# Performance work log

Measured on AMD Instinct MI355X. Metric: run time of the kernel, lower is better.

The kernel has to match this reference:

```python
import jax, jax.numpy as jnp
from jax import lax

D_MODEL = 2048
BATCH = 4
SEQ = 4096
DEPTH = 1

MEM_LEN = 256
LN_EPS = 1e-5
GLA_HEADS = 4
GLA_DV = (D_MODEL // 2) // GLA_HEADS
GLA_DK = GLA_DV // 2
GLA_GATE_RANK = 16
GLA_TAU = 16.0
GLA_CHUNK = 64
DIL_HD = 128
DIL_HEADS = (D_MODEL // 2) // DIL_HD
DIL_PATTERNS = ((128, 1), (512, 4), (2048, 16))
ROPE_THETA = 500000.0
ROPE_DIMS = DIL_HD // 4
CA_HEADS = 4
CA_HD = D_MODEL // CA_HEADS
D_FF = 5504
CONV_W = 3
DEEPNORM_ALPHA = (2.0 * DEPTH) ** 0.25
DEEPNORM_BETA = (8.0 * DEPTH) ** -0.25
IN_WIDTHS = (GLA_HEADS * GLA_DK, GLA_HEADS * GLA_DK, GLA_HEADS * GLA_DV, GLA_HEADS * GLA_DV,
             GLA_GATE_RANK, DIL_HEADS * DIL_HD, DIL_HEADS * DIL_HD, DIL_HEADS * DIL_HD)
IN_COLS = sum(IN_WIDTHS)
MIX_WIDTH = GLA_HEADS * GLA_DV + DIL_HEADS * DIL_HD


def split_cols(h, widths):
    outs, start = [], 0
    for w in widths:
        outs.append(h[..., start:start + w])
        start += w
    return outs


def layer_norm(x, g, b):
    xf = x.astype(jnp.float32)
    mu = jnp.mean(xf, axis=-1, keepdims=True)
    var = jnp.mean(jnp.square(xf - mu), axis=-1, keepdims=True)
    y = (xf - mu) * lax.rsqrt(var + LN_EPS)
    return (y * g.astype(jnp.float32) + b.astype(jnp.float32)).astype(x.dtype)


def partial_rotary(t, cos, sin):
    half = ROPE_DIMS // 2
    t1 = t[..., :half].astype(jnp.float32)
    t2 = t[..., half:ROPE_DIMS].astype(jnp.float32)
    rot = jnp.concatenate([t1 * cos - t2 * sin, t2 * cos + t1 * sin], axis=-1)
    return jnp.concatenate([rot.astype(t.dtype), t[..., ROPE_DIMS:]], axis=-1)


def gla_chunked(q, k, v, log_g):
    B, S, H, dk = q.shape
    dv = v.shape[-1]
    C = GLA_CHUNK
    N = S // C

    def chunk(t):
        return t.astype(jnp.float32).reshape(B, N, C, H, -1).transpose(0, 3, 1, 2, 4)

    qc = chunk(q) * (dk ** -0.5)
    kc, vc, gc = chunk(k), chunk(v), chunk(log_g)
    b = lax.cumsum(gc, axis=3)
    b_last = b[:, :, :, -1:, :]
    q_in = qc * jnp.exp(b)
    k_in = kc * jnp.exp(-b)
    k_end = kc * jnp.exp(b_last - b)
    causal = jnp.tril(jnp.ones((C, C), dtype=bool))
    A = jnp.where(causal, jnp.einsum('bhnik,bhnjk->bhnij', q_in, k_in), 0.0)
    o = jnp.einsum('bhnij,bhnjv->bhniv', A, vc)
    dS = jnp.einsum('bhnjk,bhnjv->bhnkv', k_end, vc)
    decay = jnp.exp(b_last[:, :, :, 0, :])

    def step(state, inp):
        dec, ds = inp
        return dec[..., None] * state + ds, state

    _, s_before = lax.scan(step, jnp.zeros((B, H, dk, dv), jnp.float32),
                           (jnp.moveaxis(decay, 2, 0), jnp.moveaxis(dS, 2, 0)))
    s_before = jnp.moveaxis(s_before, 0, 2)
    o = o + jnp.einsum('bhnik,bhnkv->bhniv', q_in, s_before)
    return o.transpose(0, 2, 3, 1, 4).reshape(B, S, H, dv)


def dilated_branch(q, k, v, window, dilation):
    B, S, H, hd = q.shape
    L = S // dilation
    band = window // dilation
    nb = -(-L // band)
    Lp = nb * band

    def to_sub(t):
        t = t.reshape(B, L, dilation, H, hd).transpose(0, 2, 3, 1, 4)
        t = jnp.pad(t, ((0, 0), (0, 0), (0, 0), (0, Lp - L), (0, 0)))
        return t.reshape(B, dilation, H, nb, band, hd)

    def with_prev(t):
        prev = jnp.pad(t[:, :, :, :-1], ((0, 0), (0, 0), (0, 0), (1, 0), (0, 0), (0, 0)))
        return jnp.concatenate([prev, t], axis=4)

    qb = to_sub(q)
    kk = with_prev(to_sub(k))
    vv = with_prev(to_sub(v))
    s = jnp.einsum('bdhnqc,bdhnkc->bdhnqk', qb, kk).astype(jnp.float32)
    qi = jnp.arange(band)[:, None] + band
    kj = jnp.arange(2 * band)[None, :]
    diff = qi - kj
    blk = jnp.arange(nb)[:, None, None]
    mask = (diff >= 0) & (diff <= band) & ((blk > 0) | (kj >= band))
    s = jnp.where(mask, s, -jnp.inf)
    m = jnp.max(s, axis=-1, keepdims=True)
    p = jnp.exp(s - m)
    den = jnp.sum(p, axis=-1, keepdims=True)
    o = jnp.einsum('bdhnqk,bdhnkc->bdhnqc', p.astype(v.dtype), vv).astype(jnp.float32) / den
    lse = (m + jnp.log(den))[..., 0]
    o = o.reshape(B, dilation, H, Lp, hd)[:, :, :, :L].transpose(0, 3, 1, 2, 4).reshape(B, S, H, hd)
    lse = lse.reshape(B, dilation, H, Lp)[:, :, :, :L].transpose(0, 3, 1, 2).reshape(B, S, H)
    return o, lse


def dilated_attention(q, k, v):
    outs, lses = [], []
    for window, dilation in DIL_PATTERNS:
        o, lse = dilated_branch(q, k, v, window, dilation)
        outs.append(o)
        lses.append(lse)
    w = jax.nn.softmax(jnp.stack(lses, axis=0), axis=0)
    return jnp.sum(w[..., None] * jnp.stack(outs, axis=0), axis=0)


def causal_dwconv(u, w, b):
    S = u.shape[1]
    up = jnp.pad(u, ((0, 0), (CONV_W - 1, 0), (0, 0)))
    y = b + w[0] * up[:, 0:S]
    for i in range(1, CONV_W):
        y = y + w[i] * up[:, i:i + S]
    return y


def setup_inputs(seed: int = 0) -> dict:
    key = jax.random.key(seed)
    ks = jax.random.split(key, 24)
    f32 = jnp.float32
    nrm = lambda k, shape, std: jax.random.normal(k, shape, f32) * std
    beta = DEEPNORM_BETA
    x = jax.random.normal(ks[0], (BATCH, SEQ, D_MODEL), f32)
    mem = jax.random.normal(ks[1], (BATCH, MEM_LEN, D_MODEL), f32)
    offs = jax.random.randint(ks[2], (BATCH, 1), 0, 4096, dtype=jnp.int32)
    positions = offs + jnp.arange(SEQ, dtype=jnp.int32)[None, :]
    col_scale = jnp.concatenate([jnp.full((w,), beta if i in (2, 7) else 1.0, f32)
                                 for i, w in enumerate(IN_WIDTHS)])
    w_in = nrm(ks[3], (DEPTH, D_MODEL, IN_COLS), D_MODEL ** -0.5) * col_scale
    gla_gate_w2 = nrm(ks[4], (DEPTH, GLA_GATE_RANK, GLA_HEADS * GLA_DK), GLA_GATE_RANK ** -0.5)
    gla_gate_b = nrm(ks[5], (DEPTH, GLA_HEADS * GLA_DK), 0.01)
    gla_norm_g = 1.0 + nrm(ks[6], (DEPTH, GLA_HEADS * GLA_DV), 0.02)
    w_out = nrm(ks[7], (DEPTH, MIX_WIDTH, D_MODEL), MIX_WIDTH ** -0.5) * beta
    ln1_g = 1.0 + nrm(ks[8], (DEPTH, D_MODEL), 0.02)
    ln1_b = nrm(ks[9], (DEPTH, D_MODEL), 0.02)
    ca_wq = nrm(ks[10], (DEPTH, D_MODEL, D_MODEL), D_MODEL ** -0.5)
    kv_scale = jnp.concatenate([jnp.ones((D_MODEL,), f32), jnp.full((D_MODEL,), beta, f32)])
    ca_wkv = nrm(ks[11], (DEPTH, D_MODEL, 2 * D_MODEL), D_MODEL ** -0.5) * kv_scale
    ca_wo = nrm(ks[12], (DEPTH, D_MODEL, D_MODEL), D_MODEL ** -0.5) * beta
    ln2_g = 1.0 + nrm(ks[13], (DEPTH, D_MODEL), 0.02)
    ln2_b = nrm(ks[14], (DEPTH, D_MODEL), 0.02)
    ffn_w_in = nrm(ks[15], (DEPTH, D_MODEL, 2 * D_FF), D_MODEL ** -0.5) * beta
    ffn_conv_w = nrm(ks[16], (DEPTH, CONV_W, 2 * D_FF), CONV_W ** -0.5)
    ffn_conv_b = nrm(ks[17], (DEPTH, 2 * D_FF), 0.02)
    ffn_w_out = nrm(ks[18], (DEPTH, D_FF, D_MODEL), D_FF ** -0.5) * beta
    ln3_g = 1.0 + nrm(ks[19], (DEPTH, D_MODEL), 0.02)
    ln3_b = nrm(ks[20], (DEPTH, D_MODEL), 0.02)
    return {"x": x, "mem": mem, "positions": positions, "w_in": w_in,
            "gla_gate_w2": gla_gate_w2, "gla_gate_b": gla_gate_b, "gla_norm_g": gla_norm_g,
            "w_out": w_out, "ln1_g": ln1_g, "ln1_b": ln1_b,
            "ca_wq": ca_wq, "ca_wkv": ca_wkv, "ca_wo": ca_wo, "ln2_g": ln2_g, "ln2_b": ln2_b,
            "ffn_w_in": ffn_w_in, "ffn_conv_w": ffn_conv_w, "ffn_conv_b": ffn_conv_b,
            "ffn_w_out": ffn_w_out, "ln3_g": ln3_g, "ln3_b": ln3_b}


def reference(x, mem, positions, w_in, gla_gate_w2, gla_gate_b, gla_norm_g, w_out, ln1_g, ln1_b,
              ca_wq, ca_wkv, ca_wo, ln2_g, ln2_b, ffn_w_in, ffn_conv_w, ffn_conv_b, ffn_w_out,
              ln3_g, ln3_b):
    B, S, D = x.shape
    M = mem.shape[1]
    inv_freq = ROPE_THETA ** (-jnp.arange(0, ROPE_DIMS, 2, dtype=jnp.float32) / ROPE_DIMS)
    ang = positions.astype(jnp.float32)[..., None] * inv_freq
    cos = jnp.cos(ang)[:, :, None, :]
    sin = jnp.sin(ang)[:, :, None, :]

    for l in range(DEPTH):
        h = x @ w_in[l]
        qg, kg, vg, rg, glr, qd, kd, vd = split_cols(h, IN_WIDTHS)
        log_g = jax.nn.log_sigmoid((glr @ gla_gate_w2[l] + gla_gate_b[l]).astype(jnp.float32)) / GLA_TAU
        o_g = gla_chunked(qg.reshape(B, S, GLA_HEADS, GLA_DK), kg.reshape(B, S, GLA_HEADS, GLA_DK),
                          vg.reshape(B, S, GLA_HEADS, GLA_DV), log_g.reshape(B, S, GLA_HEADS, GLA_DK))
        mu = jnp.mean(o_g, axis=-1, keepdims=True)
        var = jnp.mean(jnp.square(o_g - mu), axis=-1, keepdims=True)
        o_g = ((o_g - mu) * lax.rsqrt(var + LN_EPS)).reshape(B, S, GLA_HEADS * GLA_DV)
        o_g = (o_g * gla_norm_g[l].astype(jnp.float32) * jax.nn.silu(rg.astype(jnp.float32))).astype(x.dtype)
        qd = partial_rotary(qd.reshape(B, S, DIL_HEADS, DIL_HD) * (DIL_HD ** -0.5), cos, sin)
        kd = partial_rotary(kd.reshape(B, S, DIL_HEADS, DIL_HD), cos, sin)
        o_d = dilated_attention(qd, kd, vd.reshape(B, S, DIL_HEADS, DIL_HD))
        o_d = o_d.reshape(B, S, DIL_HEADS * DIL_HD).astype(x.dtype)
        mix = jnp.concatenate([o_g, o_d], axis=-1) @ w_out[l]
        x = layer_norm(DEEPNORM_ALPHA * x + mix, ln1_g[l], ln1_b[l])

        q = (x @ ca_wq[l]).reshape(B, S, CA_HEADS, CA_HD)
        mk, mv = split_cols(mem @ ca_wkv[l], (D_MODEL, D_MODEL))
        mk = mk.reshape(B, M, CA_HEADS, CA_HD)
        mv = mv.reshape(B, M, CA_HEADS, CA_HD)
        s = jnp.einsum('bshc,bmhc->bhsm', q, mk).astype(jnp.float32) * (CA_HD ** -0.5)
        p = jax.nn.softmax(s, axis=-1).astype(mv.dtype)
        o_c = jnp.einsum('bhsm,bmhc->bshc', p, mv).reshape(B, S, D_MODEL)
        x = layer_norm(DEEPNORM_ALPHA * x + o_c @ ca_wo[l], ln2_g[l], ln2_b[l])

        u = causal_dwconv(x @ ffn_w_in[l], ffn_conv_w[l], ffn_conv_b[l])
        gate, up = split_cols(u, (D_FF, D_FF))
        f = (jax.nn.silu(gate) * up) @ ffn_w_out[l]
        x = layer_norm(DEEPNORM_ALPHA * x + f, ln3_g[l], ln3_b[l])
    return x
```

## Files before the change

### kernel.hip

```cpp
#include <hip/hip_runtime.h>
#include <hip/hip_cooperative_groups.h>
#include <cstdio>
namespace cg = cooperative_groups;

#ifndef ONE_LAUNCH
#define ONE_LAUNCH 1
#endif

#define LAS __attribute__((address_space(3)))
typedef unsigned short bf16_t;
typedef short bf16x8 __attribute__((ext_vector_type(8)));
typedef short s16x4 __attribute__((ext_vector_type(4)));
typedef float f32x4 __attribute__((ext_vector_type(4)));
typedef unsigned u32x4 __attribute__((ext_vector_type(4)));
typedef unsigned u32x2 __attribute__((ext_vector_type(2)));

constexpr int T_TOK = 16384, DM = 2048, SEQ = 4096, HC = 6144, DFF = 5504;
constexpr size_t MiB = 1ull << 20;
constexpr size_t OFF_B1 = 0;
constexpr size_t OFF_B2 = 64 * MiB;
constexpr size_t OFF_WIN = 128 * MiB, OFF_WOUT = 152 * MiB, OFF_WQ = 160 * MiB, OFF_WKV = 168 * MiB, OFF_WO = 184 * MiB;
constexpr size_t OFF_MEMB = 192 * MiB, OFF_MKV = 196 * MiB;
constexpr size_t OFF_LSE = 204 * MiB;
constexpr size_t OFF_CTR = 206 * MiB;
// ... 46 lines not shown
    const unsigned a1 = a0 + 4u * (unsigned)stride;
    s16x4 r0, r1;
    asm volatile("ds_read_b64_tr_b16 %0, %2\n\tds_read_b64_tr_b16 %1, %3\n\ts_waitcnt lgkmcnt(0)" : "=&v"(r0), "=&v"(r1) : "v"(a0), "v"(a1) : "memory");
    bf16x8 f; f[0] = r0[0]; f[1] = r0[1]; f[2] = r0[2]; f[3] = r0[3]; f[4] = r1[0]; f[5] = r1[1]; f[6] = r1[2]; f[7] = r1[3]; return f;
}
__device__ __forceinline__ void tr_frag4(unsigned a, unsigned b, bf16x8 (&f)[4]) {
    s16x4 x0, x1, x2, x3, y0, y1, y2, y3;
    asm volatile("ds_read_b64_tr_b16 %0, %8\n\tds_read_b64_tr_b16 %1, %8 offset:32\n\tds_read_b64_tr_b16 %2, %8 offset:64\n\tds_read_b64_tr_b16 %3, %8 offset:96\n\t"
                 "ds_read_b64_tr_b16 %4, %9\n\tds_read_b64_tr_b16 %5, %9 offset:32\n\tds_read_b64_tr_b16 %6, %9 offset:64\n\tds_read_b64_tr_b16 %7, %9 offset:96\n\t"
                 "s_waitcnt lgkmcnt(0)"
                 : "=&v"(x0), "=&v"(x1), "=&v"(x2), "=&v"(x3), "=&v"(y0), "=&v"(y1), "=&v"(y2), "=&v"(y3) : "v"(a), "v"(b) : "memory");
#define MK(F, X, Y) F[0] = X[0]; F[1] = X[1]; F[2] = X[2]; F[3] = X[3]; F[4] = Y[0]; F[5] = Y[1]; F[6] = Y[2]; F[7] = Y[3];
    MK(f[0], x0, y0) MK(f[1], x1, y1) MK(f[2], x2, y2) MK(f[3], x3, y3)
#undef MK
}

constexpr int BM = 256, BK = 64, HALF = 128, HTB = HALF * BK * 2, NXCD = 8, WGM = 8;
__device__ __forceinline__ int lds_byte(int r, int c) { const int st = (r >> 4) * 2 + (c >> 5), rr = r & 15, cc = c & 31, ob = rr * 64 + cc * 2; return st * 1024 + (ob ^ (((ob >> 9) & 1) << 5)); }
__device__ __forceinline__ void stage_rc(int b, int& R, int& C) { const int st = b / 1024, sb = b % 1024, swz = sb ^ (((sb >> 9) & 1) << 5); R = (st >> 1) * 16 + swz / 64; C = (st & 1) * 32 + (swz % 64) / 2; }
__device__ __forceinline__ int perm32(int rho) { const int n = rho >> 4, i = rho & 15; return 8 * (i >> 2) + 4 * n + (i & 3); }

struct GemmDesc {
    const bf16_t* A; const bf16_t* Bt; void* C; const float* R; const float* rope; float* aux;
    int M, N, K, ldc, mode, G, c, rbf;
};
struct Unit { int pm, pn; };
__device__ __forceinline__ bool unit_next(const GemmDesc& d, int i, Unit& u) {
    const int nM = d.M / BM, nN = d.N / BM, nwg = nM * nN;
    const long L = (long)i * d.G + d.c; if (L >= nwg) return false;
    int wgid = (int)L; { const int q = nwg / NXCD, r = nwg % NXCD, xcd = wgid % NXCD, off = wgid / NXCD; wgid = (xcd < r ? xcd * (q + 1) : r * (q + 1) + (xcd - r) * q) + off; }
    const int nig = WGM * nN, gid = wgid / nig, fm = gid * WGM, gsz = (nM - fm) < WGM ? (nM - fm) : WGM;
    u.pm = fm + ((wgid % nig) % gsz); u.pn = (wgid % nig) / gsz; return true;
}
constexpr float DN_ALPHA = 1.189207115002721f;

__device__ __forceinline__ void gemm_epilogue(const GemmDesc& d, const f32x4 (&acc)[2][2][4][2], const Unit& u, int wr, int wc, int fr, int fq) {
    if (d.mode == 2) {
        const int row0 = u.pm * BM + wr * 64 + fr, col0 = u.pn * BM + wc * 32 + 4 * fq;
        float* C = (float*)d.C; const float* R = d.R;
#pragma unroll
        for (int ai = 0; ai < 2; ++ai)
#pragma unroll
            for (int m = 0; m < 4; ++m) {
                const size_t ro = (size_t)(row0 + ai * HALF + m * 16) * d.ldc + col0;
#pragma unroll
                for (int bj = 0; bj < 2; ++bj)
#pragma unroll
                    for (int n = 0; n < 2; ++n) {
                        f32x4 r;
                        if (d.rbf) { const u32x2 rb = *(const u32x2*)((const bf16_t*)d.R + ro + bj * HALF + n * 16); r[0] = bflo(rb.x); r[1] = bfhi(rb.x); r[2] = bflo(rb.y); r[3] = bfhi(rb.y); }
// ... 376 lines not shown
    const bf16_t* pdec = (const bf16_t*)(ws + OFF_EB) + (size_t)(b * SEQ) * 512 + hh * 128 + 16 * w + 4 * g;
    { unsigned zz = 0u; asm volatile("" : "+v"(zz)); const u32x4 zv = {zz, zz, zz, zz};
      for (int i = tid; i < 17408 / 16; i += 512) *(LAS u32x4*)(lds + ST0 + i * 16) = zv; }
    f32x4 S[4];
#pragma unroll
    for (int i = 0; i < 4; ++i) S[i] = (f32x4){0.f, 0.f, 0.f, 0.f};
    const int jt = w >> 1, it0 = 2 * (w & 1);
    GlaRegs RA, RB;
    gla_load(RA, 0, t, hq, hv, pdec); gla_load(RB, 1, t, hq, hv, pdec);
    for (int n2 = 0; n2 < 64; n2 += 2) {
#pragma unroll
      for (int par = 0; par < 2; ++par) {
        const int n = n2 + par;
        GlaRegs& R = par ? RB : RA;
        const int qs = QS0 + par * 17408, vs = VS0 + par * 9216, stc = ST0 + par * 17408, stn = ST0 + (par ^ 1) * 17408;
        gla_wait(R, n2 == 0);
        *(LAS u32x4*)(lds + qs + t * 272 + cgp * 32) = R.rq[0]; *(LAS u32x4*)(lds + qs + t * 272 + cgp * 32 + 16) = R.rq[1];
        *(LAS u32x4*)(lds + KS + t * 272 + cgp * 32) = R.rk[0]; *(LAS u32x4*)(lds + KS + t * 272 + cgp * 32 + 16) = R.rk[1];
        *(LAS u32x4*)(lds + vs + t * 144 + cgp * 16) = R.rv;
        f32x4 dc; dc[0] = bflo(R.rdec.x); dc[1] = bfhi(R.rdec.x); dc[2] = bflo(R.rdec.y); dc[3] = bfhi(R.rdec.y);
        asm volatile("" : "+v"(dc) :: "memory");
        gla_load(R, (n + 2 < 64) ? n + 2 : 63, t, hq, hv, pdec);
        LDS_BARRIER();
        { bf16x8 kf[4], qa[4], qb[4];
#pragma unroll
          for (int ks = 0; ks < 4; ++ks) { kf[ks] = frag_row(lds + KS, 272, 16 * jt, 32 * ks, idx, g); qa[ks] = frag_row(lds + qs, 272, 16 * it0, 32 * ks, idx, g); qb[ks] = frag_row(lds + qs, 272, 16 * it0 + 16, 32 * ks, idx, g); }
          asm volatile("s_waitcnt lgkmcnt(0)" ::: "memory");
          f32x4 aa = {0.f, 0.f, 0.f, 0.f}, ab = aa;
#pragma unroll
          for (int ks = 0; ks < 4; ++ks) { aa = mfma16(kf[ks], qa[ks], aa); ab = mfma16(kf[ks], qb[ks], ab); }
          const int j0 = 16 * jt + 4 * g, ia = 16 * it0 + idx, ib = ia + 16;
#pragma unroll
          for (int r = 0; r < 4; ++r) { aa[r] = (j0 + r <= ia) ? aa[r] : 0.f; ab[r] = (j0 + r <= ib) ? ab[r] : 0.f; }
          u32x2 wa, wb; wa.x = cvt_pk_bf16(aa[0], aa[1]); wa.y = cvt_pk_bf16(aa[2], aa[3]); wb.x = cvt_pk_bf16(ab[0], ab[1]); wb.y = cvt_pk_bf16(ab[2], ab[3]);
          *(LAS u32x2*)(lds + AS + ia * 144 + j0 * 2) = wa; *(LAS u32x2*)(lds + AS + ib * 144 + j0 * 2) = wb; }
        { const unsigned kaddr = lbase + KS + (unsigned)((8 * g + (idx >> 2)) * 272 + (16 * w + 4 * (idx & 3)) * 2);
          const unsigned vaddr = lbase + vs + (unsigned)((8 * g + (idx >> 2)) * 144 + (4 * (idx & 3)) * 2);
          s16x4 k00, k01, k10, k11, a0, a1, a2, a3, b0, b1, b2, b3, c0, c1, c2, c3, d0, d1, d2, d3;
          asm volatile(
              "ds_read_b64_tr_b16 %0, %20\n\tds_read_b64_tr_b16 %1, %20 offset:1088\n\tds_read_b64_tr_b16 %2, %20 offset:8704\n\tds_read_b64_tr_b16 %3, %20 offset:9792\n\t"
              "ds_read_b64_tr_b16 %4, %21\n\tds_read_b64_tr_b16 %5, %21 offset:32\n\tds_read_b64_tr_b16 %6, %21 offset:64\n\tds_read_b64_tr_b16 %7, %21 offset:96\n\t"
              "ds_read_b64_tr_b16 %8, %21 offset:576\n\tds_read_b64_tr_b16 %9, %21 offset:608\n\tds_read_b64_tr_b16 %10, %21 offset:640\n\tds_read_b64_tr_b16 %11, %21 offset:672\n\t"
              "ds_read_b64_tr_b16 %12, %21 offset:4608\n\tds_read_b64_tr_b16 %13, %21 offset:4640\n\tds_read_b64_tr_b16 %14, %21 offset:4672\n\tds_read_b64_tr_b16 %15, %21 offset:4704\n\t"
              "ds_read_b64_tr_b16 %16, %21 offset:5184\n\tds_read_b64_tr_b16 %17, %21 offset:5216\n\tds_read_b64_tr_b16 %18, %21 offset:5248\n\tds_read_b64_tr_b16 %19, %21 offset:5280\n\t"
              "s_waitcnt lgkmcnt(0)"
              : "=&v"(k00), "=&v"(k01), "=&v"(k10), "=&v"(k11), "=&v"(a0), "=&v"(a1), "=&v"(a2), "=&v"(a3), "=&v"(b0), "=&v"(b1), "=&v"(b2), "=&v"(b3),
                "=&v"(c0), "=&v"(c1), "=&v"(c2), "=&v"(c3), "=&v"(d0), "=&v"(d1), "=&v"(d2), "=&v"(d3)
              : "v"(kaddr), "v"(vaddr) : "memory");
          bf16x8 ka0, ka1, v0[4], v1[4];
          MKF(ka0, k00, k01) MKF(ka1, k10, k11)
          MKF(v0[0], a0, b0) MKF(v0[1], a1, b1) MKF(v0[2], a2, b2) MKF(v0[3], a3, b3)
          MKF(v1[0], c0, d0) MKF(v1[1], c1, d1) MKF(v1[2], c2, d2) MKF(v1[3], c3, d3)
#pragma unroll
          for (int dvt = 0; dvt < 4; ++dvt) { S[dvt] = mfma16(ka0, v0[dvt], S[dvt]); S[dvt] = mfma16(ka1, v1[dvt], S[dvt]); S[dvt] = S[dvt] * dc; }
#pragma unroll
          for (int dvt = 0; dvt < 4; ++dvt) { u32x2 wv; wv.x = cvt_pk_bf16(S[dvt][0], S[dvt][1]); wv.y = cvt_pk_bf16(S[dvt][2], S[dvt][3]);
              *(LAS u32x2*)(lds + stn + (16 * dvt + idx) * 272 + (16 * w + 4 * g) * 2) = wv; } }
        LDS_BARRIER();
        { const unsigned va = lbase + vs + (unsigned)((8 * g + (idx >> 2)) * 144 + (16 * jt + 4 * (idx & 3)) * 2);
          s16x4 x0, x1, y0, y1;
          asm volatile("ds_read_b64_tr_b16 %0, %4\n\tds_read_b64_tr_b16 %1, %4 offset:576\n\tds_read_b64_tr_b16 %2, %4 offset:4608\n\tds_read_b64_tr_b16 %3, %4 offset:5184"
                       : "=&v"(x0), "=&v"(x1), "=&v"(y0), "=&v"(y1) : "v"(va) : "memory");
          bf16x8 sf[4], qa[4], qb[4], a0f[2], a1f[2];
#pragma unroll
          for (int ks = 0; ks < 4; ++ks) { sf[ks] = frag_row(lds + stc, 272, 16 * jt, 32 * ks, idx, g); qa[ks] = frag_row(lds + qs, 272, 16 * it0, 32 * ks, idx, g); qb[ks] = frag_row(lds + qs, 272, 16 * it0 + 16, 32 * ks, idx, g); }
#pragma unroll
          for (int ks = 0; ks < 2; ++ks) { a0f[ks] = frag_row(lds + AS, 144, 16 * it0, 32 * ks, idx, g); a1f[ks] = frag_row(lds + AS, 144, 16 * it0 + 16, 32 * ks, idx, g); }
          asm volatile("s_waitcnt lgkmcnt(0)" : "+v"(x0), "+v"(x1), "+v"(y0), "+v"(y1) :: "memory");
          bf16x8 vf0, vf1;
          MKF(vf0, x0, x1) MKF(vf1, y0, y1)
          f32x4 oa = {0.f, 0.f, 0.f, 0.f}, ob = oa;
          oa = mfma16(vf0, a0f[0], oa); ob = mfma16(vf0, a1f[0], ob); oa = mfma16(vf1, a0f[1], oa); ob = mfma16(vf1, a1f[1], ob);
#pragma unroll
          for (int ks = 0; ks < 4; ++ks) { oa = mfma16(sf[ks], qa[ks], oa); ob = mfma16(sf[ks], qb[ks], ob); }
          u32x2 wa, wb; wa.x = cvt_pk_bf16(oa[0], oa[1]); wa.y = cvt_pk_bf16(oa[2], oa[3]); wb.x = cvt_pk_bf16(ob[0], ob[1]); wb.y = cvt_pk_bf16(ob[2], ob[3]);
          bf16_t* op = og + (size_t)(b * SEQ + n * 64 + 16 * it0 + idx) * 1024 + hh * 256 + sl * 64 + 16 * jt + 4 * g;
          *(u32x2*)op = wa; *(u32x2*)(op + 16 * 1024) = wb; }
      }
    }
    asm volatile("s_waitcnt vmcnt(0)" ::: "memory");
    __syncthreads();
}
#undef MKF

__device__ void dilated_item(const Params& p, int item, LAS unsigned char* lds) {
    const int tid = opaque_tid(), lane = tid & 63, w = __builtin_amdgcn_readfirstlane(tid >> 6), idx = lane & 15, g = lane >> 4;
    const int pat = item >> 10, rem = item & 1023, b = rem >> 8, head = (rem >> 5) & 7, sb = rem & 31;
    const int dsh = pat * 2, nbsh = 5 - dsh;
    const int r = sb >> nbsh, blk = sb & ((1 << nbsh) - 1);
    unsigned char* ws = p.ws;
    const bf16_t* hb = (const bf16_t*)(ws + OFF_H) + (size_t)(b * SEQ) * HC;
    const unsigned lbase = (unsigned)(size_t)lds;
    { const int piece = tid & 15;
#pragma unroll
      for (int it = 0; it < 8; ++it) {
          const int row = (tid >> 4) + 32 * it, lj = (blk - 1) * 128 + row;
          u32x4 kv = {0u, 0u, 0u, 0u}, vv = kv;
          if (lj >= 0) { const int pos = r + (lj << dsh); const bf16_t* rp = hb + (size_t)pos * HC + head * 128 + piece * 8; kv = *(const u32x4*)(rp + 4096); vv = *(const u32x4*)(rp + 5120); }
          *(LAS u32x4*)(lds + row * KV_STRIDE + piece * 16) = kv; *(LAS u32x4*)(lds + KV_BUF + row * KV_STRIDE + piece * 16) = vv;
      } }
    const int qpos = r + ((blk * 128 + 16 * w + idx) << dsh);
    bf16x8 qf[4];
    { const bf16_t* qp = hb + (size_t)qpos * HC + 3072 + head * 128 + 8 * g;
#pragma unroll
      for (int ks = 0; ks < 4; ++ks) qf[ks] = *(const bf16x8*)(qp + 32 * ks); }
    __syncthreads();
    f32x4 sc[9];
#pragma unroll
    for (int tt = 0; tt < 9; ++tt) {
        sc[tt] = (f32x4){0.f, 0.f, 0.f, 0.f};
#pragma unroll
        for (int ks = 0; ks < 4; ++ks) sc[tt] = mfma16(frag_row(lds, KV_STRIDE, 16 * (w + tt), 32 * ks, idx, g), qf[ks], sc[tt]);
    }
    const int qi = 128 + 16 * w + idx;
    float mx = -1e30f;
#pragma unroll
    for (int tt = 0; tt < 9; ++tt)
#pragma unroll
        for (int rr = 0; rr < 4; ++rr) {
            const int kj = 16 * (w + tt) + 4 * g + rr, diff = qi - kj;
            const bool valid = (diff >= 0) && (diff <= 128) && (blk > 0 || kj >= 128);
            const float s = valid ? sc[tt][rr] * LOG2E : -1e30f;
            sc[tt][rr] = s; mx = fmaxf(mx, s);
        }
    mx = fmaxf(mx, __shfl_xor(mx, 16)); mx = fmaxf(mx, __shfl_xor(mx, 32));
    float sum = 0.f;
#pragma unroll
    for (int tt = 0; tt < 9; ++tt)
#pragma unroll
// ... 5 lines not shown
#pragma unroll
    for (int s5 = 0; s5 < 5; ++s5) {
        const int ta = w + 2 * s5, tb = (s5 < 4) ? ta + 1 : ta;
        u32x4 pw; pw.x = cvt_pk_bf16(sc[2 * s5][0], sc[2 * s5][1]); pw.y = cvt_pk_bf16(sc[2 * s5][2], sc[2 * s5][3]);
        if (s5 < 4) { pw.z = cvt_pk_bf16(sc[(2 * s5 + 1) % 9][0], sc[(2 * s5 + 1) % 9][1]); pw.w = cvt_pk_bf16(sc[(2 * s5 + 1) % 9][2], sc[(2 * s5 + 1) % 9][3]); } else { pw.z = 0u; pw.w = 0u; }
        const bf16x8 pf = __builtin_bit_cast(bf16x8, pw);
        const unsigned aA = lbase + KV_BUF + (unsigned)((16 * ta + 4 * g + (idx >> 2)) * KV_STRIDE + 8 * (idx & 3));
        const unsigned aB = lbase + KV_BUF + (unsigned)((16 * tb + 4 * g + (idx >> 2)) * KV_STRIDE + 8 * (idx & 3));
        bf16x8 vf[4];
        tr_frag4(aA, aB, vf);
#pragma unroll
        for (int c = 0; c < 4; ++c) ot[c] = mfma16(vf[c], pf, ot[c]);
        tr_frag4(aA + 128, aB + 128, vf);
#pragma unroll
        for (int c = 0; c < 4; ++c) ot[4 + c] = mfma16(vf[c], pf, ot[4 + c]);
    }
    const float inv = 1.0f / sum;
    const size_t tok = (size_t)(b * SEQ + qpos);
    bf16_t* od = (bf16_t*)(ws + (pat == 0 ? OFF_B2 : (pat == 1 ? OFF_B2 + 32 * MiB : OFF_OD2)));
#pragma unroll
    for (int c = 0; c < 8; ++c) { u32x2 wv; wv.x = cvt_pk_bf16(ot[c][0] * inv, ot[c][1] * inv); wv.y = cvt_pk_bf16(ot[c][2] * inv, ot[c][3] * inv);
        *(u32x2*)(od + tok * 1024 + head * 128 + 16 * c + 4 * g) = wv; }
    if (g == 0) ((float*)(ws + OFF_LSE))[(size_t)pat * T_TOK * 8 + tok * 8 + head] = (mx + flog2(sum)) * LN2;
    __syncthreads();
}

__device__ void cross_items(const Params& p, LAS unsigned char* lds) {
    const int tid = opaque_tid(), lane = tid & 63, w = __builtin_amdgcn_readfirstlane(tid >> 6), idx = lane & 15, g = lane >> 4;
    unsigned char* ws = p.ws;
    bf16_t* oc = (bf16_t*)(ws + OFF_OC);
    const unsigned lbase = (unsigned)(size_t)lds;
    const int piece = tid & 15, srow = tid >> 4;
    const int G = (int)gridDim.x;
    u32x4 pre[8];
#define XLOAD(kvbase, c8) do { const bf16_t* _src = (kvbase) + (((c8) >= 4) ? 2048 : 0) + ((c8) & 3) * 128 + piece * 8; \
        _Pragma("unroll") for (int _it = 0; _it < 8; ++_it) pre[_it] = *(const u32x4*)(_src + (size_t)(srow + 32 * _it) * 4096); } while (0)
#define XSTORE(buf) do { _Pragma("unroll") for (int _it = 0; _it < 8; ++_it) *(LAS u32x4*)((buf) + (srow + 32 * _it) * KV_STRIDE + piece * 16) = pre[_it]; } while (0)
    int item = (int)blockIdx.x;
    if (item < 512) { const bf16_t* kvb0 = (const bf16_t*)(ws + OFF_MKV) + (size_t)((item >> 7) * 256) * 4096 + ((item >> 5) & 3) * 512; XLOAD(kvb0, 0); }
    for (; item < 512; item += G) {
        const int b = item >> 7, head = (item >> 5) & 3, qb = item & 31;
        const size_t tok = (size_t)(b * SEQ + qb * 128 + 16 * w + idx);
        const bf16_t* qrow = (const bf16_t*)(ws + OFF_B1) + tok * DM + head * 512 + 8 * g;
        const bf16_t* kvb = (const bf16_t*)(ws + OFF_MKV) + (size_t)(b * 256) * 4096 + head * 512;
        f32x4 sc[16];
#pragma unroll
        for (int kt = 0; kt < 16; ++kt) sc[kt] = (f32x4){0.f, 0.f, 0.f, 0.f};
        for (int c = 0; c < 4; ++c) {
            LAS unsigned char* buf = lds + (c & 1) * KV_BUF;
            XSTORE(buf);
            bf16x8 qf[4];
#pragma unroll
            for (int ks = 0; ks < 4; ++ks) qf[ks] = *(const bf16x8*)(qrow + c * 128 + 32 * ks);
            XLOAD(kvb, c + 1);
            LDS_BARRIER();
#pragma unroll
            for (int kt = 0; kt < 16; ++kt)
#pragma unroll
                for (int ks = 0; ks < 4; ++ks) sc[kt] = mfma16(frag_row(buf, KV_STRIDE, 16 * kt, 32 * ks, idx, g), qf[ks], sc[kt]);
        }
        const float scl = 0.04419417382415922f * LOG2E;
        float mx = -1e30f;
#pragma unroll
        for (int kt = 0; kt < 16; ++kt)
#pragma unroll
            for (int rr = 0; rr < 4; ++rr) { const float sv = sc[kt][rr] * scl; sc[kt][rr] = sv; mx = fmaxf(mx, sv); }
        mx = fmaxf(mx, __shfl_xor(mx, 16)); mx = fmaxf(mx, __shfl_xor(mx, 32));
        float sum = 0.f;
#pragma unroll
        for (int kt = 0; kt < 16; ++kt)
#pragma unroll
            for (int rr = 0; rr < 4; ++rr) { const float e = fexp2(sc[kt][rr] - mx); sc[kt][rr] = e; sum += e; }
        sum += __shfl_xor(sum, 16); sum += __shfl_xor(sum, 32);
        const float inv = 1.0f / sum;
        bf16x8 pf[8];
#pragma unroll
        for (int sx = 0; sx < 8; ++sx) { u32x4 pw; pw.x = cvt_pk_bf16(sc[2 * sx][0], sc[2 * sx][1]); pw.y = cvt_pk_bf16(sc[2 * sx][2], sc[2 * sx][3]); pw.z = cvt_pk_bf16(sc[2 * sx + 1][0], sc[2 * sx + 1][1]); pw.w = cvt_pk_bf16(sc[2 * sx + 1][2], sc[2 * sx + 1][3]);
            pf[sx] = __builtin_bit_cast(bf16x8, pw); }
        const int nitem = item + G;
        const bf16_t* nkvb = (const bf16_t*)(ws + OFF_MKV) + (size_t)(((nitem < 512 ? nitem : item) >> 7) * 256) * 4096 + (((nitem < 512 ? nitem : item) >> 5) & 3) * 512;
        for (int c = 0; c < 4; ++c) {
            LAS unsigned char* buf = lds + (c & 1) * KV_BUF;
            XSTORE(buf);
            if (c < 3) XLOAD(kvb, 5 + c); else XLOAD(nkvb, 0);
            LDS_BARRIER();
            f32x4 ot[8];
#pragma unroll
            for (int c8 = 0; c8 < 8; ++c8) ot[c8] = (f32x4){0.f, 0.f, 0.f, 0.f};
            const unsigned bb = lbase + (unsigned)((c & 1) * KV_BUF);
#pragma unroll
            for (int sx = 0; sx < 8; ++sx) {
                const unsigned aA = bb + (unsigned)((32 * sx + 4 * g + (idx >> 2)) * KV_STRIDE + 8 * (idx & 3));
                const unsigned aB = aA + 16u * KV_STRIDE;
                bf16x8 vf[4];
                tr_frag4(aA, aB, vf);
#pragma unroll
                for (int c8 = 0; c8 < 4; ++c8) ot[c8] = mfma16(vf[c8], pf[sx], ot[c8]);
                tr_frag4(aA + 128, aB + 128, vf);
#pragma unroll
                for (int c8 = 0; c8 < 4; ++c8) ot[4 + c8] = mfma16(vf[c8], pf[sx], ot[4 + c8]);
            }
#pragma unroll
// ... 267 lines not shown
#endif
#ifndef REP_SYNC
#define REP_SYNC 1
#endif
#ifndef REP_MODE
#define REP_MODE 0
#endif
#ifndef PHMASK
#define PHMASK 0xFFFFF
#endif
#define EN(x) (((PHMASK) >> (x)) & 1)
__global__ void __launch_bounds__(512, 2) fwd_megakernel(Params p) {
    extern __shared__ __attribute__((aligned(16))) unsigned char smem[];
    LAS unsigned char* lds = (LAS unsigned char*)smem;
    cg::grid_group grid = cg::this_grid();
    unsigned char* ws = p.ws;
    const int G = (int)gridDim.x, bid = (int)blockIdx.x;
    if (threadIdx.x < 2) *(LAS unsigned*)(lds + LDS_SLOT + 16 + 4 * threadIdx.x) = 0u;
    __syncthreads();
    const XcdBarrier xb = xcd_barrier_post((unsigned*)(ws + OFF_BAR), (volatile LAS unsigned*)(lds + LDS_SLOT + 16));
    if (p.ph_lo < 0) grid.sync();
    for (int ph = p.ph_lo; ph < p.ph_hi; ++ph) {
      for (int rep = 0; rep < ((ph == REP_PH) ? 2 : 1); ++rep) {
        GemmDesc gd; gd.M = 0; gd.R = nullptr; gd.rope = nullptr; gd.G = G; gd.c = bid; gd.rbf = 0; gd.aux = nullptr; gd.mode = 0; gd.A = nullptr; gd.Bt = nullptr; gd.C = nullptr; gd.N = 0; gd.K = 0; gd.ldc = 0;
        switch (ph) {
        case 0: if (EN(0)) prep_phase(p, smem); break;
        case 1: gd.A = (const bf16_t*)(ws + OFF_B1); gd.Bt = (const bf16_t*)(ws + OFF_WIN); gd.C = ws + OFF_H; gd.rope = (const float*)(ws + OFF_ROPE); gd.aux = (float*)(ws + OFF_EB); gd.M = T_TOK; gd.N = HC; gd.K = DM; gd.ldc = HC; gd.mode = 1; break;
        case 2:
            if (bid < 64) { if (EN(1) && !(rep == 1 && REP_MODE == 2)) gla_item(p, bid, lds); }
            else if (bid < 128 && !(rep == 1 && REP_MODE != 0)) { gd.A = (const bf16_t*)(ws + OFF_MEMB); gd.Bt = (const bf16_t*)(ws + OFF_WKV); gd.C = ws + OFF_MKV; gd.M = 1024; gd.N = 4096; gd.K = DM; gd.ldc = 4096; gd.mode = 0; gd.G = 64; gd.c = bid - 64; }
            break;
        case 3: if (EN(2)) merge_phase(p); break;
        case 4: gd.A = (const bf16_t*)(ws + OFF_B1); gd.Bt = (const bf16_t*)(ws + OFF_WOUT); gd.C = ws + OFF_MIX4; gd.M = T_TOK; gd.N = DM; gd.K = DM; gd.ldc = DM; gd.mode = 0; break;
        case 5: if (EN(3)) ln_phase2((const bf16_t*)(ws + OFF_MIX4), p.x, nullptr, p.ln1_g, p.ln1_b, (bf16_t*)(ws + OFF_X1B), nullptr); break;
        case 6: gd.A = (const bf16_t*)(ws + OFF_X1B); gd.Bt = (const bf16_t*)(ws + OFF_WQ); gd.C = ws + OFF_B1; gd.M = T_TOK; gd.N = DM; gd.K = DM; gd.ldc = DM; gd.mode = 0; break;
        case 7: if (EN(4)) cross_items(p, lds); break;
        case 8: gd.A = (const bf16_t*)(ws + OFF_OC); gd.Bt = (const bf16_t*)(ws + OFF_WO); gd.C = ws + OFF_MIX8; gd.M = T_TOK; gd.N = DM; gd.K = DM; gd.ldc = DM; gd.mode = 0; break;
        case 9: if (EN(3)) ln_phase2((const bf16_t*)(ws + OFF_MIX8), nullptr, (const bf16_t*)(ws + OFF_X1B), p.ln2_g, p.ln2_b, (bf16_t*)(ws + OFF_B1), nullptr); if (EN(5)) ffn_weights(p, smem); break;
        case 10: gd.A = (const bf16_t*)(ws + OFF_B1); gd.Bt = (const bf16_t*)(ws + OFF_WF1); gd.C = ws + OFF_G; gd.R = p.conv_w; gd.rope = p.conv_b; gd.aux = (float*)(ws + OFF_U);
            gd.M = T_TOK; gd.N = 11008; gd.K = DM; gd.ldc = DFF; gd.mode = 3; break;
        case 11: if (EN(6)) conv_fixup(p); break;
        case 12: gd.A = (const bf16_t*)(ws + OFF_G); gd.Bt = (const bf16_t*)(ws + OFF_WF2); gd.C = ws + OFF_MIX12; gd.M = T_TOK; gd.N = DM; gd.K = DFF; gd.ldc = DM; gd.mode = 0; break;
        case 13: if (EN(3)) ln_phase2((const bf16_t*)(ws + OFF_MIX12), nullptr, (const bf16_t*)(ws + OFF_B1), p.ln3_g, p.ln3_b, nullptr, p.out); break;
        default: break;
        }
        if (EN(7)) if (gd.M) gemm_phase(lds, gd);
        if (ph == 10 && rep == 0 && bid >= 192) wt_run(p, 1, 1376 + (bid - 192), 64, 1376 + 688, smem);
        if (ph == 2 && !(rep == 1 && REP_MODE == 1)) {
            unsigned* ctr = (unsigned*)(ws + OFF_CTR) + rep;
            for (;;) {
                if (threadIdx.x == 0) *(LAS int*)(lds + LDS_SLOT) = (int)atomicAdd(ctr, 1u);
                __syncthreads();
                const int item = *(LAS int*)(lds + LDS_SLOT);
                __syncthreads();
                if (item >= 3072) break;
                if (EN(8)) dilated_item(p, item, lds);
            }
            if (rep == 0) for (;;) {
                if (threadIdx.x == 0) *(LAS int*)(lds + LDS_SLOT) = (int)atomicAdd(ctr + 4, 1u);
                __syncthreads();
                const int j = *(LAS int*)(lds + LDS_SLOT);
                __syncthreads();
                if (j >= 768) break;
                wt_one(p, 0, j < 512 ? 768 + j : 1792 + (j - 512), smem);
            }
        }
      }
        if (ph + 1 < p.ph_hi) { for (int r = 0; r < REP_SYNC; ++r) xcd_barrier(xb); }
    }
}

extern "C" void kernel_launch(void* const* d_in, const int* in_sizes, int n_in, void* d_out, int out_size, void* d_ws, size_t ws_size, hipStream_t stream) {
    static int grid_blocks = 0;
    if (grid_blocks == 0) {
        if (ws_size < WS_NEED) { fprintf(stderr, "kernel_launch: workspace too small: %zu < %zu\n", ws_size, (size_t)WS_NEED); grid_blocks = -1; return; }
        int dev = 0, cus = 0, per_cu = 0;
        hipGetDevice(&dev);
        hipDeviceGetAttribute(&cus, hipDeviceAttributeMultiprocessorCount, dev);
        if (hipFuncSetAttribute((const void*)fwd_megakernel, hipFuncAttributeMaxDynamicSharedMemorySize, LDS_BYTES) != hipSuccess) { fprintf(stderr, "kernel_launch: hipFuncSetAttribute failed\n"); grid_blocks = -1; return; }
        hipOccupancyMaxActiveBlocksPerMultiprocessor(&per_cu, (const void*)fwd_megakernel, 512, LDS_BYTES);
        if (per_cu < 1) { fprintf(stderr, "kernel_launch: occupancy query says %d blocks per CU\n", per_cu); per_cu = 1; }
        if (per_cu > 1) per_cu = 1;
        grid_blocks = cus * per_cu;
        fprintf(stderr, "kernel_launch: grid %d (cus %d), ws %zu\n", grid_blocks, cus, ws_size);
    }
    if (grid_blocks < 0) return;
    Params p{};
    p.x = (const float*)d_in[0]; p.mem = (const float*)d_in[1]; p.pos = (const int*)d_in[2]; p.w_in = (const float*)d_in[3]; p.gate_w2 = (const float*)d_in[4]; p.gate_b = (const float*)d_in[5];
    p.norm_g = (const float*)d_in[6]; p.w_out = (const float*)d_in[7]; p.ln1_g = (const float*)d_in[8]; p.ln1_b = (const float*)d_in[9]; p.ca_wq = (const float*)d_in[10]; p.ca_wkv = (const float*)d_in[11];
    p.ca_wo = (const float*)d_in[12]; p.ln2_g = (const float*)d_in[13]; p.ln2_b = (const float*)d_in[14]; p.ffn_w_in = (const float*)d_in[15]; p.conv_w = (const float*)d_in[16]; p.conv_b = (const float*)d_in[17];
    p.ffn_w_out = (const float*)d_in[18]; p.ln3_g = (const float*)d_in[19]; p.ln3_b = (const float*)d_in[20];
// ... 15 lines not shown
```

Measured before the change: 2.174 ms.

## Fuse cross-attention into Q-projection phase and prefetch dilated KV across items

The Q-projection GEMM now uses a fixed tile order, so each block computes exactly the Q rows it later consumes in cross-attention. That lets cross-attention run right after the GEMM in the same phase, dropping a grid-wide barrier and relying only on a local fence. The dilated-attention loop now prefetches the next work item's K/V rows into registers while the current item computes. In the GLA loop, the transposed K/V LDS reads are issued before the score MFMAs so their latency overlaps. The trade-offs are higher register pressure and a hard-coded mapping that assumes a 256-block grid.

```diff
diff --git a/kernel.hip b/kernel.hip
--- a/kernel.hip
+++ b/kernel.hip
@@ -92,10 +92,14 @@
 
 struct GemmDesc {
     const bf16_t* A; const bf16_t* Bt; void* C; const float* R; const float* rope; float* aux;
-    int M, N, K, ldc, mode, G, c, rbf;
+    int M, N, K, ldc, mode, G, c, rbf, order, pad2;
 };
 struct Unit { int pm, pn; };
 __device__ __forceinline__ bool unit_next(const GemmDesc& d, int i, Unit& u) {
+    if (d.order == 1) {
+        if (i >= 2) return false;
+        const int xcd = d.c & 7, j = d.c >> 3; u.pm = 8 * xcd + (j >> 2); u.pn = 2 * (j & 3) + i; return true;
+    }
     const int nM = d.M / BM, nN = d.N / BM, nwg = nM * nN;
     const long L = (long)i * d.G + d.c; if (L >= nwg) return false;
     int wgid = (int)L; { const int q = nwg / NXCD, r = nwg % NXCD, xcd = wgid % NXCD, off = wgid / NXCD; wgid = (xcd < r ? xcd * (q + 1) : r * (q + 1) + (xcd - r) * q) + off; }
@@ -518,31 +522,32 @@
         asm volatile("" : "+v"(dc) :: "memory");
         gla_load(R, (n + 2 < 64) ? n + 2 : 63, t, hq, hv, pdec);
         LDS_BARRIER();
-        { bf16x8 kf[4], qa[4], qb[4];
-#pragma unroll
-          for (int ks = 0; ks < 4; ++ks) { kf[ks] = frag_row(lds + KS, 272, 16 * jt, 32 * ks, idx, g); qa[ks] = frag_row(lds + qs, 272, 16 * it0, 32 * ks, idx, g); qb[ks] = frag_row(lds + qs, 272, 16 * it0 + 16, 32 * ks, idx, g); }
-          asm volatile("s_waitcnt lgkmcnt(0)" ::: "memory");
-          f32x4 aa = {0.f, 0.f, 0.f, 0.f}, ab = aa;
-#pragma unroll
-          for (int ks = 0; ks < 4; ++ks) { aa = mfma16(kf[ks], qa[ks], aa); ab = mfma16(kf[ks], qb[ks], ab); }
-          const int j0 = 16 * jt + 4 * g, ia = 16 * it0 + idx, ib = ia + 16;
-#pragma unroll
-          for (int r = 0; r < 4; ++r) { aa[r] = (j0 + r <= ia) ? aa[r] : 0.f; ab[r] = (j0 + r <= ib) ? ab[r] : 0.f; }
-          u32x2 wa, wb; wa.x = cvt_pk_bf16(aa[0], aa[1]); wa.y = cvt_pk_bf16(aa[2], aa[3]); wb.x = cvt_pk_bf16(ab[0], ab[1]); wb.y = cvt_pk_bf16(ab[2], ab[3]);
-          *(LAS u32x2*)(lds + AS + ia * 144 + j0 * 2) = wa; *(LAS u32x2*)(lds + AS + ib * 144 + j0 * 2) = wb; }
-        { const unsigned kaddr = lbase + KS + (unsigned)((8 * g + (idx >> 2)) * 272 + (16 * w + 4 * (idx & 3)) * 2);
-          const unsigned vaddr = lbase + vs + (unsigned)((8 * g + (idx >> 2)) * 144 + (4 * (idx & 3)) * 2);
-          s16x4 k00, k01, k10, k11, a0, a1, a2, a3, b0, b1, b2, b3, c0, c1, c2, c3, d0, d1, d2, d3;
-          asm volatile(
+        const unsigned kaddr = lbase + KS + (unsigned)((8 * g + (idx >> 2)) * 272 + (16 * w + 4 * (idx & 3)) * 2);
+        const unsigned vaddr = lbase + vs + (unsigned)((8 * g + (idx >> 2)) * 144 + (4 * (idx & 3)) * 2);
+        s16x4 k00, k01, k10, k11, a0, a1, a2, a3, b0, b1, b2, b3, c0, c1, c2, c3, d0, d1, d2, d3;
+        asm volatile(
               "ds_read_b64_tr_b16 %0, %20\n\tds_read_b64_tr_b16 %1, %20 offset:1088\n\tds_read_b64_tr_b16 %2, %20 offset:8704\n\tds_read_b64_tr_b16 %3, %20 offset:9792\n\t"
               "ds_read_b64_tr_b16 %4, %21\n\tds_read_b64_tr_b16 %5, %21 offset:32\n\tds_read_b64_tr_b16 %6, %21 offset:64\n\tds_read_b64_tr_b16 %7, %21 offset:96\n\t"
               "ds_read_b64_tr_b16 %8, %21 offset:576\n\tds_read_b64_tr_b16 %9, %21 offset:608\n\tds_read_b64_tr_b16 %10, %21 offset:640\n\tds_read_b64_tr_b16 %11, %21 offset:672\n\t"
               "ds_read_b64_tr_b16 %12, %21 offset:4608\n\tds_read_b64_tr_b16 %13, %21 offset:4640\n\tds_read_b64_tr_b16 %14, %21 offset:4672\n\tds_read_b64_tr_b16 %15, %21 offset:4704\n\t"
-              "ds_read_b64_tr_b16 %16, %21 offset:5184\n\tds_read_b64_tr_b16 %17, %21 offset:5216\n\tds_read_b64_tr_b16 %18, %21 offset:5248\n\tds_read_b64_tr_b16 %19, %21 offset:5280\n\t"
-              "s_waitcnt lgkmcnt(0)"
+              "ds_read_b64_tr_b16 %16, %21 offset:5184\n\tds_read_b64_tr_b16 %17, %21 offset:5216\n\tds_read_b64_tr_b16 %18, %21 offset:5248\n\tds_read_b64_tr_b16 %19, %21 offset:5280"
               : "=&v"(k00), "=&v"(k01), "=&v"(k10), "=&v"(k11), "=&v"(a0), "=&v"(a1), "=&v"(a2), "=&v"(a3), "=&v"(b0), "=&v"(b1), "=&v"(b2), "=&v"(b3),
                 "=&v"(c0), "=&v"(c1), "=&v"(c2), "=&v"(c3), "=&v"(d0), "=&v"(d1), "=&v"(d2), "=&v"(d3)
               : "v"(kaddr), "v"(vaddr) : "memory");
+        { bf16x8 kf[4], qa[4], qb[4];
+#pragma unroll
+          for (int ks = 0; ks < 4; ++ks) { kf[ks] = frag_row(lds + KS, 272, 16 * jt, 32 * ks, idx, g); qa[ks] = frag_row(lds + qs, 272, 16 * it0, 32 * ks, idx, g); qb[ks] = frag_row(lds + qs, 272, 16 * it0 + 16, 32 * ks, idx, g); }
+          asm volatile("s_waitcnt lgkmcnt(0)" : "+v"(k00), "+v"(k01), "+v"(k10), "+v"(k11), "+v"(a0), "+v"(a1), "+v"(a2), "+v"(a3), "+v"(b0), "+v"(b1), "+v"(b2), "+v"(b3),
+                       "+v"(c0), "+v"(c1), "+v"(c2), "+v"(c3), "+v"(d0), "+v"(d1), "+v"(d2), "+v"(d3) :: "memory");
+          f32x4 aa = {0.f, 0.f, 0.f, 0.f}, ab = aa;
+#pragma unroll
+          for (int ks = 0; ks < 4; ++ks) { aa = mfma16(kf[ks], qa[ks], aa); ab = mfma16(kf[ks], qb[ks], ab); }
+          const int j0 = 16 * jt + 4 * g, ia = 16 * it0 + idx, ib = ia + 16;
+#pragma unroll
+          for (int r = 0; r < 4; ++r) { aa[r] = (j0 + r <= ia) ? aa[r] : 0.f; ab[r] = (j0 + r <= ib) ? ab[r] : 0.f; }
+          u32x2 wa, wb; wa.x = cvt_pk_bf16(aa[0], aa[1]); wa.y = cvt_pk_bf16(aa[2], aa[3]); wb.x = cvt_pk_bf16(ab[0], ab[1]); wb.y = cvt_pk_bf16(ab[2], ab[3]);
+          *(LAS u32x2*)(lds + AS + ia * 144 + j0 * 2) = wa; *(LAS u32x2*)(lds + AS + ib * 144 + j0 * 2) = wb; }
+        {
           bf16x8 ka0, ka1, v0[4], v1[4];
           MKF(ka0, k00, k01) MKF(ka1, k10, k11)
           MKF(v0[0], a0, b0) MKF(v0[1], a1, b1) MKF(v0[2], a2, b2) MKF(v0[3], a3, b3)
@@ -579,7 +584,21 @@
 }
 #undef MKF
 
-__device__ void dilated_item(const Params& p, int item, LAS unsigned char* lds) {
+__device__ __forceinline__ void dil_preload(const Params& p, int item, int tid, u32x4 (&pk)[8], u32x4 (&pv)[8]) {
+    const int pat = item >> 10, rem = item & 1023, b = rem >> 8, head = (rem >> 5) & 7, sb = rem & 31;
+    const int dsh = pat * 2, nbsh = 5 - dsh;
+    const int r = sb >> nbsh, blk = sb & ((1 << nbsh) - 1);
+    const bf16_t* hb = (const bf16_t*)(p.ws + OFF_H) + (size_t)(b * SEQ) * HC;
+    const int piece = tid & 15;
+#pragma unroll
+    for (int it = 0; it < 8; ++it) {
+        const int row = (tid >> 4) + 32 * it, lj = (blk - 1) * 128 + row;
+        u32x4 kv = {0u, 0u, 0u, 0u}, vv = kv;
+        if (lj >= 0) { const int pos = r + (lj << dsh); const bf16_t* rp = hb + (size_t)pos * HC + head * 128 + piece * 8; kv = *(const u32x4*)(rp + 4096); vv = *(const u32x4*)(rp + 5120); }
+        pk[it] = kv; pv[it] = vv;
+    }
+}
+__device__ __forceinline__ void dilated_item(const Params& p, int item, int next, u32x4 (&pk)[8], u32x4 (&pv)[8], LAS unsigned char* lds) {
     const int tid = opaque_tid(), lane = tid & 63, w = __builtin_amdgcn_readfirstlane(tid >> 6), idx = lane & 15, g = lane >> 4;
     const int pat = item >> 10, rem = item & 1023, b = rem >> 8, head = (rem >> 5) & 7, sb = rem & 31;
     const int dsh = pat * 2, nbsh = 5 - dsh;
@@ -589,18 +608,15 @@
     const unsigned lbase = (unsigned)(size_t)lds;
     { const int piece = tid & 15;
 #pragma unroll
-      for (int it = 0; it < 8; ++it) {
-          const int row = (tid >> 4) + 32 * it, lj = (blk - 1) * 128 + row;
-          u32x4 kv = {0u, 0u, 0u, 0u}, vv = kv;
-          if (lj >= 0) { const int pos = r + (lj << dsh); const bf16_t* rp = hb + (size_t)pos * HC + head * 128 + piece * 8; kv = *(const u32x4*)(rp + 4096); vv = *(const u32x4*)(rp + 5120); }
-          *(LAS u32x4*)(lds + row * KV_STRIDE + piece * 16) = kv; *(LAS u32x4*)(lds + KV_BUF + row * KV_STRIDE + piece * 16) = vv;
-      } }
+      for (int it = 0; it < 8; ++it) { const int row = (tid >> 4) + 32 * it;
+          *(LAS u32x4*)(lds + row * KV_STRIDE + piece * 16) = pk[it]; *(LAS u32x4*)(lds + KV_BUF + row * KV_STRIDE + piece * 16) = pv[it]; } }
     const int qpos = r + ((blk * 128 + 16 * w + idx) << dsh);
     bf16x8 qf[4];
     { const bf16_t* qp = hb + (size_t)qpos * HC + 3072 + head * 128 + 8 * g;
 #pragma unroll
       for (int ks = 0; ks < 4; ++ks) qf[ks] = *(const bf16x8*)(qp + 32 * ks); }
-    __syncthreads();
+    if (next < 3072) dil_preload(p, next, tid, pk, pv);
+    LDS_BARRIER();
     f32x4 sc[9];
 #pragma unroll
     for (int tt = 0; tt < 9; ++tt) {
@@ -652,7 +668,7 @@
     for (int c = 0; c < 8; ++c) { u32x2 wv; wv.x = cvt_pk_bf16(ot[c][0] * inv, ot[c][1] * inv); wv.y = cvt_pk_bf16(ot[c][2] * inv, ot[c][3] * inv);
         *(u32x2*)(od + tok * 1024 + head * 128 + 16 * c + 4 * g) = wv; }
     if (g == 0) ((float*)(ws + OFF_LSE))[(size_t)pat * T_TOK * 8 + tok * 8 + head] = (mx + flog2(sum)) * LN2;
-    __syncthreads();
+    LDS_BARRIER();
 }
 
 __device__ void cross_items(const Params& p, LAS unsigned char* lds) {
@@ -666,9 +682,10 @@
 #define XLOAD(kvbase, c8) do { const bf16_t* _src = (kvbase) + (((c8) >= 4) ? 2048 : 0) + ((c8) & 3) * 128 + piece * 8; \
         _Pragma("unroll") for (int _it = 0; _it < 8; ++_it) pre[_it] = *(const u32x4*)(_src + (size_t)(srow + 32 * _it) * 4096); } while (0)
 #define XSTORE(buf) do { _Pragma("unroll") for (int _it = 0; _it < 8; ++_it) *(LAS u32x4*)((buf) + (srow + 32 * _it) * KV_STRIDE + piece * 16) = pre[_it]; } while (0)
-    int item = (int)blockIdx.x;
-    if (item < 512) { const bf16_t* kvb0 = (const bf16_t*)(ws + OFF_MKV) + (size_t)((item >> 7) * 256) * 4096 + ((item >> 5) & 3) * 512; XLOAD(kvb0, 0); }
-    for (; item < 512; item += G) {
+    const int pmx = 8 * ((int)blockIdx.x & 7) + ((int)blockIdx.x >> 5), hdx = ((int)blockIdx.x >> 3) & 3;
+    const int item0 = (pmx >> 4) * 128 + hdx * 32 + 2 * (pmx & 15);
+    { const bf16_t* kvb0 = (const bf16_t*)(ws + OFF_MKV) + (size_t)((item0 >> 7) * 256) * 4096 + ((item0 >> 5) & 3) * 512; XLOAD(kvb0, 0); }
+    for (int item = item0; item < item0 + 2; ++item) {
         const int b = item >> 7, head = (item >> 5) & 3, qb = item & 31;
         const size_t tok = (size_t)(b * SEQ + qb * 128 + 16 * w + idx);
         const bf16_t* qrow = (const bf16_t*)(ws + OFF_B1) + tok * DM + head * 512 + 8 * g;
@@ -707,7 +724,7 @@
 #pragma unroll
         for (int sx = 0; sx < 8; ++sx) { u32x4 pw; pw.x = cvt_pk_bf16(sc[2 * sx][0], sc[2 * sx][1]); pw.y = cvt_pk_bf16(sc[2 * sx][2], sc[2 * sx][3]); pw.z = cvt_pk_bf16(sc[2 * sx + 1][0], sc[2 * sx + 1][1]); pw.w = cvt_pk_bf16(sc[2 * sx + 1][2], sc[2 * sx + 1][3]);
             pf[sx] = __builtin_bit_cast(bf16x8, pw); }
-        const int nitem = item + G;
+        const int nitem = (item + 1 < item0 + 2) ? item + 1 : 512;
         const bf16_t* nkvb = (const bf16_t*)(ws + OFF_MKV) + (size_t)(((nitem < 512 ? nitem : item) >> 7) * 256) * 4096 + (((nitem < 512 ? nitem : item) >> 5) & 3) * 512;
         for (int c = 0; c < 4; ++c) {
             LAS unsigned char* buf = lds + (c & 1) * KV_BUF;
@@ -1021,7 +1038,7 @@
     if (p.ph_lo < 0) grid.sync();
     for (int ph = p.ph_lo; ph < p.ph_hi; ++ph) {
       for (int rep = 0; rep < ((ph == REP_PH) ? 2 : 1); ++rep) {
-        GemmDesc gd; gd.M = 0; gd.R = nullptr; gd.rope = nullptr; gd.G = G; gd.c = bid; gd.rbf = 0; gd.aux = nullptr; gd.mode = 0; gd.A = nullptr; gd.Bt = nullptr; gd.C = nullptr; gd.N = 0; gd.K = 0; gd.ldc = 0;
+        GemmDesc gd; gd.M = 0; gd.R = nullptr; gd.rope = nullptr; gd.G = G; gd.c = bid; gd.rbf = 0; gd.order = 0; gd.pad2 = 0; gd.aux = nullptr; gd.mode = 0; gd.A = nullptr; gd.Bt = nullptr; gd.C = nullptr; gd.N = 0; gd.K = 0; gd.ldc = 0;
         switch (ph) {
         case 0: if (EN(0)) prep_phase(p, smem); break;
         case 1: gd.A = (const bf16_t*)(ws + OFF_B1); gd.Bt = (const bf16_t*)(ws + OFF_WIN); gd.C = ws + OFF_H; gd.rope = (const float*)(ws + OFF_ROPE); gd.aux = (float*)(ws + OFF_EB); gd.M = T_TOK; gd.N = HC; gd.K = DM; gd.ldc = HC; gd.mode = 1; break;
@@ -1032,8 +1049,8 @@
         case 3: if (EN(2)) merge_phase(p); break;
         case 4: gd.A = (const bf16_t*)(ws + OFF_B1); gd.Bt = (const bf16_t*)(ws + OFF_WOUT); gd.C = ws + OFF_MIX4; gd.M = T_TOK; gd.N = DM; gd.K = DM; gd.ldc = DM; gd.mode = 0; break;
         case 5: if (EN(3)) ln_phase2((const bf16_t*)(ws + OFF_MIX4), p.x, nullptr, p.ln1_g, p.ln1_b, (bf16_t*)(ws + OFF_X1B), nullptr); break;
-        case 6: gd.A = (const bf16_t*)(ws + OFF_X1B); gd.Bt = (const bf16_t*)(ws + OFF_WQ); gd.C = ws + OFF_B1; gd.M = T_TOK; gd.N = DM; gd.K = DM; gd.ldc = DM; gd.mode = 0; break;
-        case 7: if (EN(4)) cross_items(p, lds); break;
+        case 6: gd.A = (const bf16_t*)(ws + OFF_X1B); gd.Bt = (const bf16_t*)(ws + OFF_WQ); gd.C = ws + OFF_B1; gd.M = T_TOK; gd.N = DM; gd.K = DM; gd.ldc = DM; gd.mode = 0; gd.order = 1; break;
+        case 7: break;
         case 8: gd.A = (const bf16_t*)(ws + OFF_OC); gd.Bt = (const bf16_t*)(ws + OFF_WO); gd.C = ws + OFF_MIX8; gd.M = T_TOK; gd.N = DM; gd.K = DM; gd.ldc = DM; gd.mode = 0; break;
         case 9: if (EN(3)) ln_phase2((const bf16_t*)(ws + OFF_MIX8), nullptr, (const bf16_t*)(ws + OFF_X1B), p.ln2_g, p.ln2_b, (bf16_t*)(ws + OFF_B1), nullptr); if (EN(5)) ffn_weights(p, smem); break;
         case 10: gd.A = (const bf16_t*)(ws + OFF_B1); gd.Bt = (const bf16_t*)(ws + OFF_WF1); gd.C = ws + OFF_G; gd.R = p.conv_w; gd.rope = p.conv_b; gd.aux = (float*)(ws + OFF_U);
@@ -1044,16 +1061,32 @@
         default: break;
         }
         if (EN(7)) if (gd.M) gemm_phase(lds, gd);
+        if (ph == 6 && EN(4)) {
+            if (threadIdx.x == 0) { __builtin_amdgcn_fence(__ATOMIC_ACQUIRE, "agent"); asm volatile("s_waitcnt vmcnt(0)" ::: "memory"); }
+            __syncthreads();
+            cross_items(p, lds);
+        }
         if (ph == 10 && rep == 0 && bid >= 192) wt_run(p, 1, 1376 + (bid - 192), 64, 1376 + 688, smem);
         if (ph == 2 && !(rep == 1 && REP_MODE == 1)) {
             unsigned* ctr = (unsigned*)(ws + OFF_CTR) + rep;
-            for (;;) {
+            if (EN(8)) {
                 if (threadIdx.x == 0) *(LAS int*)(lds + LDS_SLOT) = (int)atomicAdd(ctr, 1u);
                 __syncthreads();
-                const int item = *(LAS int*)(lds + LDS_SLOT);
+                int item = *(LAS int*)(lds + LDS_SLOT);
                 __syncthreads();
-                if (item >= 3072) break;
-                if (EN(8)) dilated_item(p, item, lds);
+                if (item < 3072) {
+                    u32x4 pk[8], pv[8];
+                    dil_preload(p, item, opaque_tid(), pk, pv);
+                    while (item < 3072) {
+                        if (threadIdx.x == 0) *(LAS int*)(lds + LDS_SLOT) = (int)atomicAdd(ctr, 1u);
+                        LDS_BARRIER();
+                        const int next = *(LAS int*)(lds + LDS_SLOT);
+                        dilated_item(p, item, next, pk, pv, lds);
+                        item = next;
+                    }
+                }
+                asm volatile("s_waitcnt vmcnt(0)" ::: "memory");
+                __syncthreads();
             }
             if (rep == 0) for (;;) {
                 if (threadIdx.x == 0) *(LAS int*)(lds + LDS_SLOT) = (int)atomicAdd(ctr + 4, 1u);
@@ -1065,7 +1098,7 @@
             }
         }
       }
-        if (ph + 1 < p.ph_hi) { for (int r = 0; r < REP_SYNC; ++r) xcd_barrier(xb); }
+        if (ph + 1 < p.ph_hi && ph != 6) { for (int r = 0; r < REP_SYNC; ++r) xcd_barrier(xb); }
     }
 }
 
```

Result: no change. 2.161 ms, median of 2 (-0.6%).
